# Performance work log

Hardware: AMD Instinct MI355X
Metric: run time of the kernel (lower is better)

The kernel has to match this reference:

```python
import jax, jax.numpy as jnp
from jax import lax

D_MODEL = 1024
BATCH = 8
SEQ = 4096
DEPTH = 4

GRID_W = 64
CTX_LEN = 256
N_MIXERS = 3
D_FF = 2816
EPS = 1e-6
Q_BLOCK = 128
ROPE_THETA = 10000.0
N_MOD = 9

A_HEADS = 8
A_NOPE = 128
A_ROPE = 64
A_V = 128
A_Q_RANK = 384
A_KV_RANK = 256

B_HEADS = 8
B_KV_HEADS = 2
B_HEAD_DIM = 128
B_GROUP = B_HEADS // B_KV_HEADS

C_HEADS = 16
C_HEAD_DIM = 64
C_WIN_ROWS = 8
C_WIN_COLS = 16

N_A_LAYERS = (DEPTH + 2) // 3
N_B_LAYERS = (DEPTH + 1) // 3
N_C_LAYERS = DEPTH // 3


def rmsnorm(x, g):
    xf = x.astype(jnp.float32)
    y = xf * lax.rsqrt(jnp.mean(xf * xf, axis=-1, keepdims=True) + EPS)
    return (y * g.astype(jnp.float32)).astype(x.dtype)


def axial_rope(rows, rot_dim):
    n = rot_dim // 4
    inv_freq = ROPE_THETA ** (-jnp.arange(n, dtype=jnp.float32) / n)
    t = jnp.arange(rows * GRID_W, dtype=jnp.int32)
    r = (t // GRID_W).astype(jnp.float32)
    col = (t % GRID_W).astype(jnp.float32)
    ang = jnp.concatenate([r[:, None] * inv_freq[None, :], col[:, None] * inv_freq[None, :]], axis=-1)
    return jnp.cos(ang), jnp.sin(ang)


def apply_rope(x, cos, sin):
    half = x.shape[-1] // 2
    xf = x.astype(jnp.float32)
    x1, x2 = xf[..., :half], xf[..., half:]
    cs, sn = cos[None, :, None, :], sin[None, :, None, :]
    return jnp.concatenate([x1 * cs - x2 * sn, x2 * cs + x1 * sn], axis=-1).astype(x.dtype)


def blocked_attention(q, k, v, scale):
    b, t, hk, g, dk = q.shape
    nb = t // Q_BLOCK
    qb = jnp.moveaxis(q.reshape(b, nb, Q_BLOCK, hk, g, dk), 1, 0)

    def one_block(qi):
        s = jnp.einsum('bqhgd,bshd->bhgqs', qi, k, preferred_element_type=jnp.float32) * scale
        p = jax.nn.softmax(s, axis=-1).astype(v.dtype)
        return jnp.einsum('bhgqs,bshd->bqhgd', p, v)

    o = lax.map(one_block, qb)
    return jnp.moveaxis(o, 0, 1).reshape(b, t, hk * g * v.shape[-1])


def half_ffn(x, g, shift, scale, gate, w13, w2):
    h = rmsnorm(x, g) * (1 + scale) + shift
    hg, hu = jnp.split(h @ w13, 2, axis=-1)
    return x + 0.5 * gate * ((jax.nn.silu(hg) * hu) @ w2)


def mla_qkv(h, w_in, q_norm_g, kv_norm_g, w_uq, w_ukv, rope, with_q):
    b, t, _ = h.shape
    if with_q:
        proj = h @ w_in
        c_q, rest = proj[..., :A_Q_RANK], proj[..., A_Q_RANK:]
    else:
        rest = h @ w_in[:, A_Q_RANK:]
    c_kv, k_r = rest[..., :A_KV_RANK], rest[..., A_KV_RANK:]
    kv = (rmsnorm(c_kv, kv_norm_g) @ w_ukv).reshape(b, t, A_HEADS, A_NOPE + A_V)
    k_nope, v = kv[..., :A_NOPE], kv[..., A_NOPE:]
    k_r = k_r[:, :, None, :]
    if rope is not None:
        k_r = apply_rope(k_r, *rope)
    k = jnp.concatenate([k_nope, jnp.broadcast_to(k_r, (b, t, A_HEADS, A_ROPE))], axis=-1)
    q = None
    if with_q:
        q = (rmsnorm(c_q, q_norm_g) @ w_uq).reshape(b, t, A_HEADS, A_NOPE + A_ROPE)
        if rope is not None:
            q = jnp.concatenate([q[..., :A_NOPE], apply_rope(q[..., A_NOPE:], *rope)], axis=-1)
    return q, k, v


def mixer_mla(h, hc, w_in, q_norm_g, kv_norm_g, w_uq, w_ukv, w_o, rope, ctx_out):
    scale = (A_NOPE + A_ROPE) ** -0.5
    q, k, v = mla_qkv(h, w_in, q_norm_g, kv_norm_g, w_uq, w_ukv, rope, True)
    qc, kc, vc = mla_qkv(hc, w_in, q_norm_g, kv_norm_g, w_uq, w_ukv, None, ctx_out)
    o_lat = blocked_attention(q[:, :, :, None], jnp.concatenate([kc, k], axis=1),
                              jnp.concatenate([vc, v], axis=1), scale) @ w_o
    o_ctx = None
    if ctx_out:
        o_ctx = blocked_attention(qc[:, :, :, None], kc, vc, scale) @ w_o
    return o_lat, o_ctx


def gqa_qkv(h, w_qkv, q_norm_g, k_norm_g, rope, with_q):
    b, t, _ = h.shape
    qw = B_HEADS * B_HEAD_DIM
    kw = B_KV_HEADS * B_HEAD_DIM
    if with_q:
        proj = h @ w_qkv
        q, rest = proj[..., :qw], proj[..., qw:]
    else:
        rest = h @ w_qkv[:, qw:]
    k = rmsnorm(rest[..., :kw].reshape(b, t, B_KV_HEADS, B_HEAD_DIM), k_norm_g)
    v = rest[..., kw:].reshape(b, t, B_KV_HEADS, B_HEAD_DIM)
    if rope is not None:
        k = apply_rope(k, *rope)
    if with_q:
        q = rmsnorm(q.reshape(b, t, B_HEADS, B_HEAD_DIM), q_norm_g)
        if rope is not None:
            q = apply_rope(q, *rope)
        q = q.reshape(b, t, B_KV_HEADS, B_GROUP, B_HEAD_DIM)
    else:
        q = None
    return q, k, v


def mixer_gqa(h, hc, w_qkv, q_norm_g, k_norm_g, w_o, rope, ctx_out):
    scale = B_HEAD_DIM ** -0.5
    q, k, v = gqa_qkv(h, w_qkv, q_norm_g, k_norm_g, rope, True)
    qc, kc, vc = gqa_qkv(hc, w_qkv, q_norm_g, k_norm_g, None, ctx_out)
    o_lat = blocked_attention(q, jnp.concatenate([kc, k], axis=1),
                              jnp.concatenate([vc, v], axis=1), scale) @ w_o
    o_ctx = None
    if ctx_out:
        o_ctx = blocked_attention(qc, kc, vc, scale) @ w_o
    return o_lat, o_ctx


def mixer_neighbourhood(h, hc, w_qkv, rpb, w_o, ctx_out):
    b, t, _ = h.shape
    rows = t // GRID_W
    kr = min(C_WIN_ROWS, rows)
    hd = C_HEADS * C_HEAD_DIM
    scale = C_HEAD_DIM ** -0.5
    proj = h @ w_qkv
    qg = proj[..., :hd].reshape(b, rows, GRID_W, C_HEADS, C_HEAD_DIM)
    kg = proj[..., hd:2 * hd].reshape(b, rows, GRID_W, C_HEADS, C_HEAD_DIM)
    vg = proj[..., 2 * hd:].reshape(b, rows, GRID_W, C_HEADS, C_HEAD_DIM)
    tc = hc.shape[1]
    if ctx_out:
        pc = hc @ w_qkv
        qc = pc[..., :hd].reshape(b, tc, C_HEADS, C_HEAD_DIM)
        pc = pc[..., hd:]
    else:
        pc = hc @ w_qkv[:, hd:]
    kc = pc[..., :hd].reshape(b, tc, C_HEADS, C_HEAD_DIM)
    vc = pc[..., hd:].reshape(b, tc, C_HEADS, C_HEAD_DIM)

    cols = jnp.arange(GRID_W, dtype=jnp.int32)
    col_start = jnp.clip(cols - C_WIN_COLS // 2, 0, GRID_W - C_WIN_COLS)
    col_idx = col_start[:, None] + jnp.arange(C_WIN_COLS, dtype=jnp.int32)[None, :]
    col_off = col_idx - cols[:, None] + (C_WIN_COLS - 1)

    def one_row(r):
        r0 = jnp.clip(r - kr // 2, 0, rows - kr)
        k_rows = lax.dynamic_slice_in_dim(kg, r0, kr, axis=1)
        v_rows = lax.dynamic_slice_in_dim(vg, r0, kr, axis=1)
        k_win = k_rows[:, :, col_idx]
        v_win = v_rows[:, :, col_idx]
        q_r = lax.dynamic_index_in_dim(qg, r, axis=1, keepdims=False)
        s_loc = jnp.einsum('bqhd,bkqwhd->bhqkw', q_r, k_win, preferred_element_type=jnp.float32) * scale
        row_off = r0 + jnp.arange(kr, dtype=jnp.int32) - r + (C_WIN_ROWS - 1)
        bias = rpb[:, row_off[:, None, None], col_off[None, :, :]]
        s_loc = s_loc + jnp.transpose(bias, (0, 2, 1, 3)).astype(jnp.float32)[None]
        s_ctx = jnp.einsum('bqhd,bchd->bhqc', q_r, kc, preferred_element_type=jnp.float32) * scale
        s = jnp.concatenate([s_ctx, s_loc.reshape(b, C_HEADS, GRID_W, kr * C_WIN_COLS)], axis=-1)
        p = jax.nn.softmax(s, axis=-1).astype(vg.dtype)
        p_ctx = p[..., :tc]
        p_loc = p[..., tc:].reshape(b, C_HEADS, GRID_W, kr, C_WIN_COLS)
        return (jnp.einsum('bhqc,bchd->bqhd', p_ctx, vc)
                + jnp.einsum('bhqkw,bkqwhd->bqhd', p_loc, v_win))

    o = lax.map(one_row, jnp.arange(rows, dtype=jnp.int32))
    o_lat = jnp.moveaxis(o, 0, 1).reshape(b, t, hd) @ w_o
    o_ctx = None
    if ctx_out:
        o_ctx = blocked_attention(qc[:, :, :, None], kc, vc, scale) @ w_o
    return o_lat, o_ctx


def _dense(k, shape, fan_in, gain=1.0):
    return jax.random.normal(k, shape, jnp.float32) * (gain * fan_in ** -0.5)


def _gain(k, shape):
    return 1.0 + 0.02 * jax.random.normal(k, shape, jnp.float32)


def setup_inputs(seed: int = 0) -> dict:
    key = jax.random.key(seed)
    ks = jax.random.split(key, 32)
    D = D_MODEL
    return {
        'x': jax.random.normal(ks[0], (BATCH, SEQ, D), jnp.float32),
        'c': jax.random.normal(ks[1], (BATCH, D), jnp.float32),
        'ctx': jax.random.normal(ks[2], (BATCH, CTX_LEN, D), jnp.float32),
        'c_ctx': jax.random.normal(ks[3], (D,), jnp.float32),
        'norm_g': _gain(ks[4], (DEPTH, 3, D)),
        'w_mod': _dense(ks[5], (DEPTH, D, N_MOD * D), D, 0.5),
        'b_mod': 0.02 * jax.random.normal(ks[6], (DEPTH, N_MOD * D), jnp.float32),
        'ffn1_w13': _dense(ks[7], (DEPTH, D, 2 * D_FF), D),
        'ffn1_w2': _dense(ks[8], (DEPTH, D_FF, D), D_FF),
        'ffn2_w13': _dense(ks[9], (DEPTH, D, 2 * D_FF), D),
        'ffn2_w2': _dense(ks[10], (DEPTH, D_FF, D), D_FF),
        'a_w_in': _dense(ks[11], (N_A_LAYERS, D, A_Q_RANK + A_KV_RANK + A_ROPE), D),
        'a_q_norm': _gain(ks[12], (N_A_LAYERS, A_Q_RANK)),
        'a_kv_norm': _gain(ks[13], (N_A_LAYERS, A_KV_RANK)),
        'a_w_uq': _dense(ks[14], (N_A_LAYERS, A_Q_RANK, A_HEADS * (A_NOPE + A_ROPE)), A_Q_RANK),
        'a_w_ukv': _dense(ks[15], (N_A_LAYERS, A_KV_RANK, A_HEADS * (A_NOPE + A_V)), A_KV_RANK),
        'a_w_o': _dense(ks[16], (N_A_LAYERS, A_HEADS * A_V, D), A_HEADS * A_V),
        'b_w_qkv': _dense(ks[17], (N_B_LAYERS, D, (B_HEADS + 2 * B_KV_HEADS) * B_HEAD_DIM), D),
        'b_q_norm': _gain(ks[18], (N_B_LAYERS, B_HEAD_DIM)),
        'b_k_norm': _gain(ks[19], (N_B_LAYERS, B_HEAD_DIM)),
        'b_w_o': _dense(ks[20], (N_B_LAYERS, B_HEADS * B_HEAD_DIM, D), B_HEADS * B_HEAD_DIM),
        'c_w_qkv': _dense(ks[21], (N_C_LAYERS, D, 3 * C_HEADS * C_HEAD_DIM), D),
        'c_rpb': 0.1 * jax.random.normal(ks[22], (N_C_LAYERS, C_HEADS, 2 * C_WIN_ROWS - 1, 2 * C_WIN_COLS - 1), jnp.float32),
        'c_w_o': _dense(ks[23], (N_C_LAYERS, C_HEADS * C_HEAD_DIM, D), C_HEADS * C_HEAD_DIM),
        'final_norm_g': _gain(ks[24], (D,)),
    }


def reference(x, c, ctx, c_ctx, norm_g, w_mod, b_mod, ffn1_w13, ffn1_w2, ffn2_w13, ffn2_w2,
              a_w_in, a_q_norm, a_kv_norm, a_w_uq, a_w_ukv, a_w_o,
              b_w_qkv, b_q_norm, b_k_norm, b_w_o,
              c_w_qkv, c_rpb, c_w_o, final_norm_g):
    rows = x.shape[1] // GRID_W
    rope_a = axial_rope(rows, A_ROPE)
    rope_b = axial_rope(rows, B_HEAD_DIM)
    xc = ctx
    sc = jax.nn.silu(c)[:, None, :]
    scc = jax.nn.silu(c_ctx)
    for i in range(DEPTH):
        ctx_out = i < DEPTH - 1
        m = jnp.split(sc @ w_mod[i] + b_mod[i], N_MOD, axis=-1)
        mc = jnp.split(scc @ w_mod[i] + b_mod[i], N_MOD, axis=-1)
        x = half_ffn(x, norm_g[i, 0], m[0], m[1], m[2], ffn1_w13[i], ffn1_w2[i])
        xc = half_ffn(xc, norm_g[i, 0], mc[0], mc[1], mc[2], ffn1_w13[i], ffn1_w2[i])
        h = rmsnorm(x, norm_g[i, 1]) * (1 + m[4]) + m[3]
        hc = rmsnorm(xc, norm_g[i, 1]) * (1 + mc[4]) + mc[3]
# ... rest of the reference not shown
```

## Files before the change

### kernel.hip

```cpp
#include <hip/hip_runtime.h>
#include <hip/hip_bf16.h>
#include <hip/hip_cooperative_groups.h>
#include <cstdio>
#include <cstdint>
namespace cg = cooperative_groups;
typedef unsigned short bf16_t;
constexpr int DM = 1024, NB = 8, SEQ = 4096, ML = NB * SEQ, CTXL = 256, MC = NB * CTXL, MT = ML + MC, DFF = 2816, DEPTH = 4;
constexpr float EPS = 1e-6f;
constexpr float LOG2_THETA = 13.287712379549449f;
constexpr size_t MiB = 1u << 20;
constexpr size_t WS_MOD = 1 * MiB, WS_SS = 3 * MiB, WS_GM = 5 * MiB, WS_SWUP = 6 * MiB, WS_SWPR = 8 * MiB, WS_XC = 9 * MiB, WS_W = 17 * MiB, WS_XN = 174 * MiB, WS_TMP = 242 * MiB, WS_END = 532 * MiB;
constexpr size_t T_XG2 = 188 * MiB;
constexpr size_t W_LAYER = 17301504, W_13A = 0, W_2A = 5767168, W_13B = 8650752, W_2B = 14417920;
constexpr size_t W_MX = 69206016, W_ASZ = 2949120, W_A_IN = 0, W_A_UQ = 786432, W_A_UKV = 1376256, W_A_O = 1900544;
constexpr size_t W_MXB = W_MX + 2 * W_ASZ, W_B_QKV = 0, W_B_O = 1572864;
constexpr size_t W_MXC = W_MXB + 2621440, W_C_QKV = 0, W_C_O = 3145728;
static_assert(W_MXC + 4194304 == 81920000 && WS_W + 81920000ull * 2 <= WS_XN, "weight map");
constexpr size_t T_ACT = 0;
constexpr size_t T_AQ = 0, T_ACQN = 102 * MiB, T_ACKVN = 128 * MiB, T_AKR = 146 * MiB, T_AKV = 152 * MiB, T_APROJ = 152 * MiB;
constexpr size_t T_PROJ = 0;
static_assert(WS_TMP + T_AKV + (size_t)MT * 2048 * 2 <= WS_END && WS_TMP + (size_t)MT * 3072 * 2 <= WS_END, "tmp map");
constexpr int LDS_BYTES = 147456;

struct KP { const float* in[25]; float* out; unsigned char* ws; };
// ... 115 lines not shown
        for (int bj = 0; bj < 2; ++bj)
#pragma unroll
            for (int n = 0; n < 2; ++n) bv[bj][n] = SS ? *(const f32x4*)(SW + (size_t)mb * ldsw + col0 + bj * HALF + 4 * n) : (f32x4){0.f, 0.f, 0.f, 0.f};
#pragma unroll
        for (int ai = 0; ai < 2; ++ai)
#pragma unroll
            for (int m = 0; m < 4; ++m) { const int row = row0 + ai * HALF + m * 16; bf16_t* rowp = O + (size_t)row * ldc + col0;
                const float rstd = SS ? __builtin_amdgcn_rsqf(SS[row] * (1.0f / 1024.0f) + NEPS) : 1.0f;
#pragma unroll
                for (int bj = 0; bj < 2; ++bj) { const f32x4 v0 = acc[ai][bj][m][0] * rstd + bv[bj][0], v1 = acc[ai][bj][m][1] * rstd + bv[bj][1];
                    u32x4 w; w.x = cvt_pk_bf16(v0[0], v0[1]); w.y = cvt_pk_bf16(v0[2], v0[3]); w.z = cvt_pk_bf16(v1[0], v1[1]); w.w = cvt_pk_bf16(v1[2], v1[3]);
                    *(u32x4*)(rowp + bj * HALF) = w; } }
    }
};
struct EpiRes {
    static constexpr bool PERM = false, AFTER_DRAIN = false;
    int l, s;
    __device__ __forceinline__ void operator()(const f32x4 (&acc)[2][2][4][2], const Unit& u, int wr, int wc, int fr, int fq) const {
        const auto kp = KARGS(); unsigned char* ws = kp->ws;
        const bool first = (l == 0 && s == 2);
        float* dstL = kp->out; float* dstC = (float*)(ws + WS_XC);
        const float* srcL = first ? kp->in[0] : dstL; const float* srcC = first ? kp->in[2] : dstC;
        const float* gate = (const float*)(ws + WS_MOD) + (size_t)l * 9 * 9216 + (s == 2 ? 2 : (s == 9 ? 5 : 8)) * 1024; const float f = s == 9 ? 1.0f : 0.5f;
        const int nxt = s == 2 ? l * 3 + 1 : (s == 9 ? l * 3 + 2 : l * 3 + 3);
        const float* gm = nxt < 12 ? (const float*)(ws + WS_GM) + (size_t)nxt * 9 * 1024 : nullptr;
        bf16_t* XG = s == 9 ? (bf16_t*)(ws + WS_TMP + T_XG2) : (bf16_t*)(ws + WS_XN); float* SS = (float*)(ws + WS_SS) + (size_t)(nxt < 12 ? nxt : 0) * MT;
        const int pm = u.pm; const int mb = pm < 128 ? (pm >> 4) : 8;
        const float* src = pm < 128 ? srcL + (size_t)pm * 256 * 1024 : srcC + (size_t)(pm - 128) * 256 * 1024;
        float* dst = pm < 128 ? dstL + (size_t)pm * 256 * 1024 : dstC + (size_t)(pm - 128) * 256 * 1024;
        const float* gp = gate + (size_t)mb * 9216;
        const int col0 = u.pn * BM + wc * 32 + 4 * fq;
        f32x4 gv[2][2], gmv[2][2];
#pragma unroll
        for (int bj = 0; bj < 2; ++bj)
#pragma unroll
            for (int n = 0; n < 2; ++n) { gv[bj][n] = *(const f32x4*)(gp + col0 + bj * HALF + n * 16) * f;
                gmv[bj][n] = gm ? *(const f32x4*)(gm + (size_t)mb * 1024 + col0 + bj * HALF + n * 16) : (f32x4){0.f, 0.f, 0.f, 0.f}; }
#pragma unroll
        for (int ai = 0; ai < 2; ++ai)
#pragma unroll
            for (int m = 0; m < 4; ++m) { const int r = ai * HALF + wr * 64 + m * 16 + fr; const size_t off = (size_t)r * 1024 + col0; float ss = 0.f;
#pragma unroll
                for (int bj = 0; bj < 2; ++bj)
#pragma unroll
                    for (int n = 0; n < 2; ++n) { const f32x4 b = *(const f32x4*)(src + off + bj * HALF + n * 16);
                        const f32x4 o = b + gv[bj][n] * acc[ai][bj][m][n];
                        *(f32x4*)(dst + off + bj * HALF + n * 16) = o;
                        if (gm) { ss += (o[0] * o[0] + o[1] * o[1]) + (o[2] * o[2] + o[3] * o[3]); const f32x4 xg = o * gmv[bj][n];
                            u32x2 w; w.x = cvt_pk_bf16(xg[0], xg[1]); w.y = cvt_pk_bf16(xg[2], xg[3]);
                            *(u32x2*)(XG + (size_t)pm * 256 * 1024 + off + bj * HALF + n * 16) = w; } }
                if (gm) { ss += __shfl_xor(ss, 16); ss += __shfl_xor(ss, 32);
                    if (fq == 0) __hip_atomic_fetch_add(SS + pm * 256 + r, ss, __ATOMIC_RELAXED, __HIP_MEMORY_SCOPE_AGENT); } }
    }
};
template <class Epi, class Sched, bool ALIGN_EPI = false, bool SP2 = false>
__device__ __forceinline__ void gemm_phase(PG8_LAS unsigned char* lds, const Gemm g, const Sched& S, const Epi& E) {
    int tid_ = threadIdx.x; asm volatile("" : "+v"(tid_)); const int tid = tid_, wid = __builtin_amdgcn_readfirstlane(tid >> 6), lane = tid & 63, wr = wid >> 2, wc = wid & 3, fr = lane & 15, fq = lane >> 4;
    const int K = g.K;
    unsigned voffA[2], voffB[2];
#pragma unroll
    for (int i = 0; i < 2; ++i) { int R, C; stage_rc(tid * 16 + i * 8192, R, C); const int Rb = Epi::PERM ? ((R & ~31) + perm32(R & 31)) : R;
        voffA[i] = (unsigned)(R * K + C) * 2u; voffB[i] = (unsigned)(Rb * K + C) * 2u; }
    const size_t kstep = (size_t)(BK * 2);
    const size_t hstep = (size_t)HALF * K * 2;
    const size_t tstep = 2 * hstep;
// ... 114 lines not shown
using f32x16 = __attribute__((ext_vector_type(16))) float;
using u32x4  = __attribute__((ext_vector_type(4))) unsigned;
#define SBAR() __builtin_amdgcn_sched_barrier(0)
__device__ __forceinline__ int crow(int r, int hi) { return (r & 3) + 8 * (r >> 2) + 4 * hi; }
__device__ __forceinline__ unsigned cvtpk(float lo, float hi) { unsigned r; asm volatile("v_cvt_pk_bf16_f32 %0, %1, %2" : "=v"(r) : "v"(lo), "v"(hi)); return r; }
__device__ __forceinline__ bf16x8 ld8(const bf16_t* p) { return *reinterpret_cast<const bf16x8*>(p); }
__device__ __forceinline__ unsigned short f2bf1(float f) { unsigned u = __builtin_bit_cast(unsigned, f); return (unsigned short)((u + 0x7fffu + ((u >> 16) & 1u)) >> 16); }

struct AUnit {
  const bf16_t* q;
  const bf16_t* k1c; const bf16_t* k1l;
  const bf16_t* k2c; const bf16_t* k2l;
  const bf16_t* vc; const bf16_t* vl;
  bf16_t* o;
  int nt, nctx; float C;
  int R0, klo; const float* rpb;
};

__device__ __forceinline__ void partialSM(f32x16& p0, f32x16& p1, float& m_reg, float& mn, float& alpha, const float C, const float thr) {
  float pmax = p0[0];
#pragma unroll
  for (int r = 1; r < 16; ++r) pmax = fmaxf(pmax, p0[r]);
#pragma unroll
  for (int r = 0; r < 16; ++r) pmax = fmaxf(pmax, p1[r]);
  { auto rr = __builtin_amdgcn_permlane32_swap(__float_as_uint(pmax), __float_as_uint(pmax), false, false);
    pmax = fmaxf(__uint_as_float(rr[0]), __uint_as_float(rr[1])); }
  if (__builtin_expect(__all(pmax - m_reg <= thr), 1)) { mn = m_reg; alpha = 1.f; }
  else { mn = fmaxf(m_reg, pmax); alpha = __builtin_amdgcn_exp2f((m_reg - mn) * C); m_reg = mn; }
  float mnC = -mn * C;
#pragma unroll
// ... 76 lines not shown
  __syncthreads();
  int qrow = 0, qcol = 0, r0w = 0, cs = 0;
  if constexpr (MODE == 1) {
    if (u.nt > u.nctx) { for (int e = tid; e < 15 * 128; e += 512) { const int ro = e >> 7, d = (e & 127) - 64; T[e] = (d >= -15 && d <= 15) ? 8.0f * u.rpb[ro * 31 + d + 15] : 0.f; } }
    qrow = u.R0 + (wid >> 1); qcol = (wid & 1) * 32 + r32;
    r0w = qrow - 4; r0w = r0w < 0 ? 0 : (r0w > 56 ? 56 : r0w);
    cs = qcol - 8; cs = cs < 0 ? 0 : (cs > 48 ? 48 : cs);
  }
  const float C = u.C, thr = 8.0f * 1.4426950408889634f / C;
  float m_reg = -1e30f, l_reg = 0; f32x16 o[NO] = {}; bf16x8 qr[NDR];
  char* qlds = lds + OFF_Q + wid * 4096 + lane * 16;
  const bf16_t* Qw = u.q + (unsigned)((wid * 32 + r32) * LDQ + hi * 8);
#pragma unroll
  for (int d0 = 0; d0 < NDR; ++d0) qr[d0] = ld8(Qw + d0 * 16);
  if constexpr (DK == 192) {
#pragma unroll
    for (int d0 = 0; d0 < 4; ++d0) *reinterpret_cast<bf16x8*>(qlds + d0 * 1024) = ld8(Qw + (8 + d0) * 16); }
  const int sr = tid >> 4, sc = (tid & 15) * 8, sr6 = tid >> 3, sc6 = (tid & 7) * 8;
  const unsigned kof = (DK >= 128 ? (unsigned)(sr * LDK1 + sc) : (unsigned)(sr6 * LDK1 + sc6)) * 2u, k2of = (unsigned)(sr6 * LDK2 + sc6) * 2u, vof = (DV == 128 ? (unsigned)(sr * LDV + sc) : (unsigned)(sr6 * LDV + sc6)) * 2u;
  const int vb0 = (int)(uintptr_t)V_lds + v_rd_base(lane);
  struct { bf16x8 k0, k1, k2, v0, v1; } st[SD];
#define TILEP(bc, bl, ld, j) ((const char*)((j) < u.nctx ? (bc) + (long)(j) * 64 * (ld) : (bl) + (long)((j) - u.nctx) * 64 * (ld)))
#define LDB(base, off) (*reinterpret_cast<const bf16x8*>((base) + (off)))
#define SLOAD(i, j) do { const char* kp_ = TILEP(u.k1c, u.k1l, LDK1, j); const char* vp_ = TILEP(u.vc, u.vl, LDV, j); \
    if constexpr (DK >= 128) { st[i].k0 = LDB(kp_, kof); st[i].k1 = LDB(kp_ + 32 * LDK1 * 2, kof); } \
    if constexpr (DK == 192) { const char* k2_ = TILEP(u.k2c, u.k2l, LDK2, j); st[i].k2 = LDB(k2_, k2of); } \
    if constexpr (DK == 64) { st[i].k0 = LDB(kp_, kof); } \
    if constexpr (DV == 128) { st[i].v0 = LDB(vp_, vof); st[i].v1 = LDB(vp_ + 32 * LDV * 2, vof); } \
    else { st[i].v0 = LDB(vp_, vof); } } while (0)
#define SWRITE(b, i) do { \
    if constexpr (DV == 128) { *(bf16x8*)(V_lds + (b) * VBYT + v_st<DV>(sr, sc)) = st[i].v0; *(bf16x8*)(V_lds + (b) * VBYT + v_st<DV>(32 + sr, sc)) = st[i].v1; } \
    else { *(bf16x8*)(V_lds + (b) * VBYT + v_st<DV>(sr6, sc6)) = st[i].v0; } \
// ... 60 lines not shown
#ifndef REP_ATTN
#define REP_ATTN 1
#endif
#ifndef REP_UP
#define REP_UP 1
#endif
#ifndef REP_NORM
#define REP_NORM 1
#endif
#ifndef REP_PLAIN
#define REP_PLAIN 1
#endif
#ifndef EXTRA_SYNCS
#define EXTRA_SYNCS 0
#endif
#ifndef REP_PRO
#define REP_PRO 1
#endif
#ifndef REP_PRE
#define REP_PRE 1
#endif
#ifndef REP_A1
#define REP_A1 1
#endif

#define LAS __attribute__((address_space(3)))
typedef float f32x4 __attribute__((ext_vector_type(4)));
typedef unsigned u32x4v __attribute__((ext_vector_type(4)));
typedef unsigned u32x2v __attribute__((ext_vector_type(2)));

// ... 201 lines not shown
    for (int i = 0; i < 4; ++i) invf[i] = __builtin_amdgcn_exp2f(-(float)((sub * 4 + i) & 15) * (LOG2_THETA / 16.0f));
    for (int row = gw; row < ML; row += NGW) {
        bf16_t* qp = Q + (size_t)row * 1536 + head * 192 + 128 + sub * 4;
        const u32x2v a = *(const u32x2v*)qp, b = *(const u32x2v*)(qp + 32);
        const float x1[4] = {bflo(a.x), bfhi(a.x), bflo(a.y), bfhi(a.y)}, x2[4] = {bflo(b.x), bfhi(b.x), bflo(b.y), bfhi(b.y)};
        const int t = row & 4095; const float pos = (float)(sub < 4 ? (t >> 6) : (t & 63));
        float o1[4], o2[4];
#pragma unroll
        for (int i = 0; i < 4; ++i) { const float ang = pos * invf[i]; const float cs = __cosf(ang), sn = __sinf(ang);
            o1[i] = x1[i] * cs - x2[i] * sn; o2[i] = x2[i] * cs + x1[i] * sn; }
        u32x2v w1, w2; w1.x = pk2(o1[0], o1[1]); w1.y = pk2(o1[2], o1[3]); w2.x = pk2(o2[0], o2[1]); w2.y = pk2(o2[2], o2[3]);
        *(u32x2v*)qp = w1; *(u32x2v*)(qp + 32) = w2;
    }
}
__device__ __forceinline__ void gqa_normrope_phase(bf16_t* PROJ, const float* gq, const float* gk, int gw, int NGW, int lane) {
    const float invf = __builtin_amdgcn_exp2f(-(float)(lane & 31) * (LOG2_THETA / 32.0f));
    for (int row = gw; row < MT; row += NGW) {
        bf16_t* pr = PROJ + (size_t)row * 1536;
        const bool lat = row < ML; const int t = row & 4095; const float pos = (float)(lane < 32 ? (t >> 6) : (t & 63));
        const float ang = pos * invf; const float cs = lat ? __cosf(ang) : 1.0f, sn = lat ? __sinf(ang) : 0.0f;
#pragma unroll 2
        for (int hh = 0; hh < 10; ++hh) {
            bf16_t* hp = pr + hh * 128; const float* g = hh < 8 ? gq : gk;
            const float x1 = bf2f(hp[lane]), x2 = bf2f(hp[64 + lane]);
            const float rstd = __builtin_amdgcn_rsqf(wave_sum(x1 * x1 + x2 * x2) * (1.0f / 128.0f) + EPS);
            const float y1 = x1 * rstd * g[lane], y2 = x2 * rstd * g[64 + lane];
            hp[lane] = (bf16_t)f2bf(y1 * cs - y2 * sn); hp[64 + lane] = (bf16_t)f2bf(y2 * cs + y1 * sn);
        }
    }
}

__device__ __forceinline__ void attn_phase(int kind, const KP& p, int jm, char* lds, int G) {
    unsigned char* ws = p.ws; bf16_t* XN = (bf16_t*)(ws + WS_XN);
    const int bid = blockIdx.x;
#if AEN & 1
    if (kind == 0) {
        const bf16_t* Q = (const bf16_t*)(ws + WS_TMP + T_AQ); const bf16_t* KV = (const bf16_t*)(ws + WS_TMP + T_AKV); const bf16_t* KR = (const bf16_t*)(ws + WS_TMP + T_AKR);
        const int nlat = 1024, ntot = nlat + 64;
        for (int uidx = bid; uidx < ntot; uidx += G) {
            att::AUnit u; int b, h; size_t qrow;
            if (uidx < nlat) { const int rnd = uidx / G, xcd = bid & 7, slot = bid >> 3; const int pair = rnd * 16 + xcd * 2 + (slot >> 4); b = pair >> 3; h = pair & 7; qrow = (size_t)b * SEQ + (size_t)(slot & 15) * 256; u.nt = 68; }
            else { const int c = uidx - nlat; b = c >> 3; h = c & 7; qrow = (size_t)ML + (size_t)b * CTXL; u.nt = 4; }
            const size_t crow0 = (size_t)ML + (size_t)b * CTXL, lrow0 = (size_t)b * SEQ;
            u.q = Q + qrow * 1536 + h * 192;
            u.k1c = KV + crow0 * 2048 + h * 256; u.k1l = KV + lrow0 * 2048 + h * 256;
            u.k2c = KR + crow0 * 64; u.k2l = KR + lrow0 * 64;
            u.vc = u.k1c + 128; u.vl = u.k1l + 128;
            u.o = XN + qrow * 1024 + h * 128; u.nctx = 4; u.C = 0.07216878364870322f * 1.4426950408889634f;
            u.R0 = 0; u.klo = 0; u.rpb = nullptr;
            att::attn_unit<192, 128, 0, 1, 1536, 2048, 64, 2048, 1024>(u, lds);
        }
    }
#endif
#if AEN & 2
    if (kind == 1) {
        const bf16_t* PR = (const bf16_t*)(ws + WS_TMP + T_PROJ);
        const int nlat = 1024, ntot = nlat + 64;
        for (int uidx = bid; uidx < ntot; uidx += G) {
            att::AUnit u; int b, h; size_t qrow;
            if (uidx < nlat) { const int rnd = uidx / G, xcd = bid & 7, slot = bid >> 3; const int pair = rnd * 16 + xcd * 2 + (slot >> 4); b = pair >> 3; h = pair & 7; qrow = (size_t)b * SEQ + (size_t)(slot & 15) * 256; u.nt = 68; }
            else { const int c = uidx - nlat; b = c >> 3; h = c & 7; qrow = (size_t)ML + (size_t)b * CTXL; u.nt = 4; }
            const int kvh = h >> 2;
            const size_t crow0 = (size_t)ML + (size_t)b * CTXL, lrow0 = (size_t)b * SEQ;
            u.q = PR + qrow * 1536 + h * 128;
            u.k1c = PR + crow0 * 1536 + 1024 + kvh * 128; u.k1l = PR + lrow0 * 1536 + 1024 + kvh * 128;
            u.k2c = nullptr; u.k2l = nullptr;
            u.vc = u.k1c + 256; u.vl = u.k1l + 256;
            u.o = XN + qrow * 1024 + h * 128; u.nctx = 4; u.C = 0.08838834764831845f * 1.4426950408889634f;
            u.R0 = 0; u.klo = 0; u.rpb = nullptr;
            att::attn_unit<128, 128, 0, 2, 1536, 1536, 64, 1536, 1024>(u, lds);
        }
    }
#endif
#if AEN & 4
    if (kind == 2) {
        const bf16_t* PR = (const bf16_t*)(ws + WS_TMP + T_PROJ);
        const float* rpb = p.in[22] + (size_t)jm * 16 * 15 * 31;
        const int nlat = 2048, ntot = nlat + 128;
        for (int uidx = bid; uidx < ntot; uidx += G) {
            att::AUnit u; int b, h; size_t qrow; u.R0 = 0; u.klo = 0;
            if (uidx < nlat) { const int rnd = uidx / G, xcd = bid & 7, slot = bid >> 3; const int pair = rnd * 16 + xcd * 2 + (slot >> 4); b = pair >> 4; h = pair & 15;
                const int R0 = (slot & 15) * 4; qrow = (size_t)b * SEQ + (size_t)R0 * 64;
                int klo = R0 - 4; klo = klo < 0 ? 0 : (klo > 56 ? 56 : klo);
                int khi = R0 - 1; khi = khi < 0 ? 0 : (khi > 56 ? 56 : khi); khi += 7;
                if (((khi - klo + 1) & 1) != 0) { if (khi < 63) ++khi; else --klo; }
                u.R0 = R0; u.klo = klo; u.nt = 4 + (khi - klo + 1); }
            else { const int c = uidx - nlat; b = c >> 4; h = c & 15; qrow = (size_t)ML + (size_t)b * CTXL; u.nt = 4; }
            const size_t crow0 = (size_t)ML + (size_t)b * CTXL, lrow0 = (size_t)b * SEQ + (size_t)u.klo * 64;
            u.q = PR + qrow * 3072 + h * 64;
            u.k1c = PR + crow0 * 3072 + 1024 + h * 64; u.k1l = PR + lrow0 * 3072 + 1024 + h * 64;
            u.k2c = nullptr; u.k2l = nullptr;
            u.vc = u.k1c + 1024; u.vl = u.k1l + 1024;
            u.o = XN + qrow * 1024 + h * 64; u.nctx = 4; u.C = 0.125f * 1.4426950408889634f;
            u.rpb = rpb + (size_t)h * 15 * 31;
            att::attn_unit<64, 64, 1, 2, 3072, 3072, 64, 3072, 1024>(u, lds);
        }
    }
#endif
}

#define XB_TMO      128
#define XB_XCNT(j)  (256  + 64 * (j))
#define XB_XSUB(j)  (1280 + 64 * (j))
#define XB_XGEN(j)  (2304 + 64 * (j))
#define XB_TOP      3328
#define XB_TOPGEN   3392
#define XCD_BAR_WORDS 3456
#define XB_SPIN_CAP (1u << 18)

// ... 82 lines not shown
    for (int rep_ = 0; rep_ < REP_PRE; ++rep_) {
    if (ACTIVE()) { int tl_ = threadIdx.x; asm volatile("" : "+v"(tl_)); pre_phase(p, lds, tl_, tl_ & 63, __builtin_amdgcn_readfirstlane(tl_ >> 6), G); }
    SEAM(); }
    for (int l = 0; l < DEPTH; ++l) {
        const int kind = l % 3, jm = l / 3;
        const float* modl = MOD + (size_t)l * 9 * 9216;
        bf16_t* WL = Wb + (size_t)l * W_LAYER;
        for (int s = 0; s < 13; ++s) {
            int type;
            switch (s) {
            case 1: case 11: type = T_UP; break;
            case 2: case 9: case 12: type = T_RES; break;
            case 4: type = T_PLAIN; break;
            case 5: type = kind == 0 ? T_ELT_A1 : (kind == 1 ? T_ELT_B : T_SKIP); break;
            case 6: type = kind == 0 ? T_PLAIN : T_SKIP; break;
            case 7: type = kind == 0 ? T_ELT_A2 : T_SKIP; break;
            case 8: type = T_ATTN; break;
            default: type = T_SKIP; break;
            }
            if (type == T_SKIP) continue;
            if (ACTIVE()) {
                int tl_ = threadIdx.x; asm volatile("" : "+v"(tl_)); const int lane = tl_ & 63; const int gw = blockIdx.x * 8 + __builtin_amdgcn_readfirstlane(tl_ >> 6);
                switch (type) {
#if EN & 2
                case T_UP: { const int half = s == 1 ? 0 : 1;
                    pg8::Gemm g{half ? (const bf16_t*)(tmp + T_XG2) : XN, WL + (half ? W_13B : W_13A), MT, 2 * DFF, DM}; pg8::StaticOrder S; S.init(MT, 2 * DFF, G, (int)blockIdx.x, DM, 0);
                    pg8::EpiSwiglu E{l, half};
                    pg8::gemm_phase<pg8::EpiSwiglu, pg8::StaticOrder, true, true>(lds, g, S, E); } break;
#endif
#if EN & 4
                case T_RES: { const bf16_t* gA; const bf16_t* gB; int gK;
                    if (s == 9) { gA = XN; gK = 1024; gB = kind == 0 ? Wb + W_MX + (size_t)jm * W_ASZ + W_A_O : (kind == 1 ? Wb + W_MXB + W_B_O : Wb + W_MXC + W_C_O); }
                    else { gA = (const bf16_t*)(tmp + T_ACT); gK = DFF; gB = WL + (s == 2 ? W_2A : W_2B); }
                    pg8::Gemm g{gA, gB, MT, DM, gK}; pg8::StaticOrder S; S.init(MT, DM, G, (int)blockIdx.x, gK, 0);
                    pg8::EpiRes E{l, s};
                    pg8::gemm_phase<pg8::EpiRes, pg8::StaticOrder, true, true>(lds, g, S, E); } break;
#endif
#if EN & 8
                case T_PLAIN: {
                    const int ngem = s == 6 ? 2 : 1;
                    for (int gi = 0; gi < ngem; ++gi) {
                        const bf16_t* gA; const bf16_t* gB; int gN, gK; bf16_t* gO; int ssidx = -1;
                        if (s == 4) { gA = XN; gK = 1024; ssidx = l * 3 + 1;
                            if (kind == 0)      { gB = Wb + W_MX + (size_t)jm * W_ASZ + W_A_IN; gN = 768; gO = (bf16_t*)(tmp + T_APROJ); }
                            else if (kind == 1) { gB = Wb + W_MXB + W_B_QKV; gN = 1536; gO = (bf16_t*)(tmp + T_PROJ); }
                            else                { gB = Wb + W_MXC + W_C_QKV; gN = 3072; gO = (bf16_t*)(tmp + T_PROJ); } }
                        else if (gi == 0) { gA = (const bf16_t*)(tmp + T_ACQN); gB = Wb + W_MX + (size_t)jm * W_ASZ + W_A_UQ; gN = 1536; gK = 384; gO = (bf16_t*)(tmp + T_AQ); }
                        else { gA = (const bf16_t*)(tmp + T_ACKVN); gB = Wb + W_MX + (size_t)jm * W_ASZ + W_A_UKV; gN = 2048; gK = 256; gO = (bf16_t*)(tmp + T_AKV); }
                        pg8::Gemm g{gA, gB, MT, gN, gK}; pg8::StaticOrder S; S.init(MT, gN, G, (int)blockIdx.x, gK, 0);
                        pg8::EpiBf16N E{gO, gN, ssidx, l};
                        pg8::gemm_phase<pg8::EpiBf16N, pg8::StaticOrder, true, true>(lds, g, S, E);
                        __syncthreads();
                    } } break;
#endif
#if EN & 16
                case T_ELT_A1: mla_norm_phase((const bf16_t*)(tmp + T_APROJ), p.in[12] + (size_t)jm * 384, p.in[13] + (size_t)jm * 256,
                                              (bf16_t*)(tmp + T_ACQN), (bf16_t*)(tmp + T_ACKVN), (bf16_t*)(tmp + T_AKR), gw, NGW, lane); break;
                case T_ELT_A2: mla_qrope_phase((bf16_t*)(tmp + T_AQ), gw, NGW, lane); break;
                case T_ELT_B: gqa_normrope_phase((bf16_t*)(tmp + T_PROJ), p.in[18] + (size_t)jm * 128, p.in[19] + (size_t)jm * 128, gw, NGW, lane); break;
#endif
#if EN & 32
                case T_ATTN: attn_phase(kind, p, jm, (char*)lds_raw, G); break;
#endif
                default: break;
                }
            }
            SEAM();
            { const int nrep_ = (type == T_ATTN) ? REP_ATTN : (type == T_UP) ? REP_UP : (type == T_PLAIN) ? REP_PLAIN : (type == T_ELT_A1) ? REP_A1 : 1;
              if (repc + 1 < nrep_) { ++repc; --s; } else repc = 0; }
        }
    }
    for (int es_ = 0; es_ < EXTRA_SYNCS; ++es_) { XcdBarrier bar_; bar_.bar = (unsigned*)KARGS()->ws + 4096; bar_.x = xb_xcc_id(); bar_.st = (volatile LAS unsigned*)(lds + 131072 + 320) + 8; xcd_barrier(bar_); }
    if (ACTIVE()) { int tl_ = threadIdx.x; asm volatile("" : "+v"(tl_)); final_norm_phase(p.out, p.in[24], blockIdx.x * 8 + __builtin_amdgcn_readfirstlane(tl_ >> 6), NGW, tl_ & 63); }
#undef SEAM
#undef ACTIVE
}

extern "C" void kernel_launch(void* const* d_in, const int* in_sizes, int n_in, void* d_out, int out_size, void* d_ws, size_t ws_size, hipStream_t stream) {
    static int grid = 0;
    if (grid == 0) {
        if (n_in != 25 || out_size != ML * DM || ws_size < WS_END) { fprintf(stderr, "kernel_launch: unexpected shapes: n_in %d out %d ws %zu (need %zu)\n", n_in, out_size, ws_size, (size_t)WS_END); grid = -1; return; }
        int dev = 0, cus = 0, per_cu = 0;
        hipGetDevice(&dev); hipDeviceGetAttribute(&cus, hipDeviceAttributeMultiprocessorCount, dev);
// ... 17 lines not shown
```

Before: 9.844 ms.

## Skip last-layer context rows, fuse MLA q-rope into attention, vectorize epilogues

In the last layer, the context-stream work is dropped: the context-row GEMMs (second FFN, output projection, q up-projection) and the context attention units no longer run, because their outputs are never used. The separate MLA q-rope elementwise phase is removed and the rotary embedding is applied to the decoupled q part inside the attention unit when it loads q. The GQA norm+rope phase is rewritten to use vectorized 4-element loads and shuffles, and the residual epilogue switches to a permuted column layout with 8 contiguous floats per lane and wider bf16 stores. These changes cut redundant GEMM rows, one grid-wide phase with its sync, and memory transactions, at the cost of more complex per-lane indexing and extra rope math inside attention.

```diff
diff --git a/kernel.hip b/kernel.hip
--- a/kernel.hip
+++ b/kernel.hip
@@ -153,41 +153,42 @@
     }
 };
 struct EpiRes {
-    static constexpr bool PERM = false, AFTER_DRAIN = false;
-    int l, s;
+    static constexpr bool PERM = true, AFTER_DRAIN = false;
+    int l, s_in;
     __device__ __forceinline__ void operator()(const f32x4 (&acc)[2][2][4][2], const Unit& u, int wr, int wc, int fr, int fq) const {
         const auto kp = KARGS(); unsigned char* ws = kp->ws;
+        const bool skipn = (s_in & 16) != 0; const int s = s_in & 15;
         const bool first = (l == 0 && s == 2);
         float* dstL = kp->out; float* dstC = (float*)(ws + WS_XC);
         const float* srcL = first ? kp->in[0] : dstL; const float* srcC = first ? kp->in[2] : dstC;
         const float* gate = (const float*)(ws + WS_MOD) + (size_t)l * 9 * 9216 + (s == 2 ? 2 : (s == 9 ? 5 : 8)) * 1024; const float f = s == 9 ? 1.0f : 0.5f;
         const int nxt = s == 2 ? l * 3 + 1 : (s == 9 ? l * 3 + 2 : l * 3 + 3);
-        const float* gm = nxt < 12 ? (const float*)(ws + WS_GM) + (size_t)nxt * 9 * 1024 : nullptr;
+        const float* gm = (nxt < 12 && !skipn) ? (const float*)(ws + WS_GM) + (size_t)nxt * 9 * 1024 : nullptr;
         bf16_t* XG = s == 9 ? (bf16_t*)(ws + WS_TMP + T_XG2) : (bf16_t*)(ws + WS_XN); float* SS = (float*)(ws + WS_SS) + (size_t)(nxt < 12 ? nxt : 0) * MT;
         const int pm = u.pm; const int mb = pm < 128 ? (pm >> 4) : 8;
         const float* src = pm < 128 ? srcL + (size_t)pm * 256 * 1024 : srcC + (size_t)(pm - 128) * 256 * 1024;
         float* dst = pm < 128 ? dstL + (size_t)pm * 256 * 1024 : dstC + (size_t)(pm - 128) * 256 * 1024;
         const float* gp = gate + (size_t)mb * 9216;
-        const int col0 = u.pn * BM + wc * 32 + 4 * fq;
+        const int col0 = u.pn * BM + wc * 32 + 8 * fq;
         f32x4 gv[2][2], gmv[2][2];
 #pragma unroll
         for (int bj = 0; bj < 2; ++bj)
 #pragma unroll
-            for (int n = 0; n < 2; ++n) { gv[bj][n] = *(const f32x4*)(gp + col0 + bj * HALF + n * 16) * f;
-                gmv[bj][n] = gm ? *(const f32x4*)(gm + (size_t)mb * 1024 + col0 + bj * HALF + n * 16) : (f32x4){0.f, 0.f, 0.f, 0.f}; }
+            for (int n = 0; n < 2; ++n) { gv[bj][n] = *(const f32x4*)(gp + col0 + bj * HALF + n * 4) * f;
+                gmv[bj][n] = gm ? *(const f32x4*)(gm + (size_t)mb * 1024 + col0 + bj * HALF + n * 4) : (f32x4){0.f, 0.f, 0.f, 0.f}; }
 #pragma unroll
         for (int ai = 0; ai < 2; ++ai)
 #pragma unroll
             for (int m = 0; m < 4; ++m) { const int r = ai * HALF + wr * 64 + m * 16 + fr; const size_t off = (size_t)r * 1024 + col0; float ss = 0.f;
 #pragma unroll
-                for (int bj = 0; bj < 2; ++bj)
-#pragma unroll
-                    for (int n = 0; n < 2; ++n) { const f32x4 b = *(const f32x4*)(src + off + bj * HALF + n * 16);
-                        const f32x4 o = b + gv[bj][n] * acc[ai][bj][m][n];
-                        *(f32x4*)(dst + off + bj * HALF + n * 16) = o;
-                        if (gm) { ss += (o[0] * o[0] + o[1] * o[1]) + (o[2] * o[2] + o[3] * o[3]); const f32x4 xg = o * gmv[bj][n];
-                            u32x2 w; w.x = cvt_pk_bf16(xg[0], xg[1]); w.y = cvt_pk_bf16(xg[2], xg[3]);
-                            *(u32x2*)(XG + (size_t)pm * 256 * 1024 + off + bj * HALF + n * 16) = w; } }
+                for (int bj = 0; bj < 2; ++bj) {
+                    const f32x4 b0 = *(const f32x4*)(src + off + bj * HALF), b1 = *(const f32x4*)(src + off + bj * HALF + 4);
+                    const f32x4 o0 = b0 + gv[bj][0] * acc[ai][bj][m][0], o1 = b1 + gv[bj][1] * acc[ai][bj][m][1];
+                    *(f32x4*)(dst + off + bj * HALF) = o0; *(f32x4*)(dst + off + bj * HALF + 4) = o1;
+                    if (gm) { ss += ((o0[0] * o0[0] + o0[1] * o0[1]) + (o0[2] * o0[2] + o0[3] * o0[3])) + ((o1[0] * o1[0] + o1[1] * o1[1]) + (o1[2] * o1[2] + o1[3] * o1[3]));
+                        const f32x4 x0 = o0 * gmv[bj][0], x1 = o1 * gmv[bj][1];
+                        u32x4 w; w.x = cvt_pk_bf16(x0[0], x0[1]); w.y = cvt_pk_bf16(x0[2], x0[3]); w.z = cvt_pk_bf16(x1[0], x1[1]); w.w = cvt_pk_bf16(x1[2], x1[3]);
+                        *(u32x4*)(XG + (size_t)pm * 256 * 1024 + off + bj * HALF) = w; } }
                 if (gm) { ss += __shfl_xor(ss, 16); ss += __shfl_xor(ss, 32);
                     if (fq == 0) __hip_atomic_fetch_add(SS + pm * 256 + r, ss, __ATOMIC_RELAXED, __HIP_MEMORY_SCOPE_AGENT); } }
     }
@@ -332,6 +333,7 @@
   const bf16_t* vc; const bf16_t* vl;
   bf16_t* o;
   int nt, nctx; float C;
+  int rope, qpos0;
   int R0, klo; const float* rpb;
 };
 
@@ -438,8 +440,15 @@
 #pragma unroll
   for (int d0 = 0; d0 < NDR; ++d0) qr[d0] = ld8(Qw + d0 * 16);
   if constexpr (DK == 192) {
-#pragma unroll
-    for (int d0 = 0; d0 < 4; ++d0) *reinterpret_cast<bf16x8*>(qlds + d0 * 1024) = ld8(Qw + (8 + d0) * 16); }
+    bf16x8 f0 = ld8(Qw + 8 * 16), f1 = ld8(Qw + 9 * 16), f2 = ld8(Qw + 10 * 16), f3 = ld8(Qw + 11 * 16);
+    if (u.rope) { const int t = u.qpos0 + wid * 32 + r32; const float pr = (float)(t >> 6), pc = (float)(t & 63);
+#pragma unroll
+      for (int e = 0; e < 8; ++e) { const float invf = __builtin_amdgcn_exp2f(-(float)(8 * hi + e) * (13.287712379549449f / 16.0f));
+        { const float ang = pr * invf, cs = __cosf(ang), sn = __sinf(ang); const float x1 = __builtin_bit_cast(float, (unsigned)(unsigned short)f0[e] << 16), x2 = __builtin_bit_cast(float, (unsigned)(unsigned short)f2[e] << 16);
+          f0[e] = (short)f2bf1(x1 * cs - x2 * sn); f2[e] = (short)f2bf1(x2 * cs + x1 * sn); }
+        { const float ang = pc * invf, cs = __cosf(ang), sn = __sinf(ang); const float x1 = __builtin_bit_cast(float, (unsigned)(unsigned short)f1[e] << 16), x2 = __builtin_bit_cast(float, (unsigned)(unsigned short)f3[e] << 16);
+          f1[e] = (short)f2bf1(x1 * cs - x2 * sn); f3[e] = (short)f2bf1(x2 * cs + x1 * sn); } } }
+    *reinterpret_cast<bf16x8*>(qlds) = f0; *reinterpret_cast<bf16x8*>(qlds + 1024) = f1; *reinterpret_cast<bf16x8*>(qlds + 2048) = f2; *reinterpret_cast<bf16x8*>(qlds + 3072) = f3; }
   const int sr = tid >> 4, sc = (tid & 15) * 8, sr6 = tid >> 3, sc6 = (tid & 7) * 8;
   const unsigned kof = (DK >= 128 ? (unsigned)(sr * LDK1 + sc) : (unsigned)(sr6 * LDK1 + sc6)) * 2u, k2of = (unsigned)(sr6 * LDK2 + sc6) * 2u, vof = (DV == 128 ? (unsigned)(sr * LDV + sc) : (unsigned)(sr6 * LDV + sc6)) * 2u;
   const int vb0 = (int)(uintptr_t)V_lds + v_rd_base(lane);
@@ -530,6 +539,9 @@
 #ifndef EXTRA_SYNCS
 #define EXTRA_SYNCS 0
 #endif
+#ifndef REP_RES0
+#define REP_RES0 1
+#endif
 #ifndef REP_PRO
 #define REP_PRO 1
 #endif
@@ -761,29 +773,46 @@
     }
 }
 __device__ __forceinline__ void gqa_normrope_phase(bf16_t* PROJ, const float* gq, const float* gk, int gw, int NGW, int lane) {
-    const float invf = __builtin_amdgcn_exp2f(-(float)(lane & 31) * (LOG2_THETA / 32.0f));
+    const int hsel = lane >> 5, part = (lane >> 4) & 1, q = lane & 15, cofs = part * 64 + q * 4;
+    const f32x4 gq4 = *(const f32x4*)(gq + cofs), gk4 = *(const f32x4*)(gk + cofs);
+    float invf[4];
+#pragma unroll
+    for (int e = 0; e < 4; ++e) invf[e] = __builtin_amdgcn_exp2f(-(float)((q * 4 + e) & 31) * (LOG2_THETA / 32.0f));
     for (int row = gw; row < MT; row += NGW) {
-        bf16_t* pr = PROJ + (size_t)row * 1536;
-        const bool lat = row < ML; const int t = row & 4095; const float pos = (float)(lane < 32 ? (t >> 6) : (t & 63));
-        const float ang = pos * invf; const float cs = lat ? __cosf(ang) : 1.0f, sn = lat ? __sinf(ang) : 0.0f;
-#pragma unroll 2
-        for (int hh = 0; hh < 10; ++hh) {
-            bf16_t* hp = pr + hh * 128; const float* g = hh < 8 ? gq : gk;
-            const float x1 = bf2f(hp[lane]), x2 = bf2f(hp[64 + lane]);
-            const float rstd = __builtin_amdgcn_rsqf(wave_sum(x1 * x1 + x2 * x2) * (1.0f / 128.0f) + EPS);
-            const float y1 = x1 * rstd * g[lane], y2 = x2 * rstd * g[64 + lane];
-            hp[lane] = (bf16_t)f2bf(y1 * cs - y2 * sn); hp[64 + lane] = (bf16_t)f2bf(y2 * cs + y1 * sn);
+        bf16_t* pr = PROJ + (size_t)row * 1536 + hsel * 128 + cofs;
+        u32x2v raw[5];
+#pragma unroll
+        for (int i = 0; i < 5; ++i) raw[i] = *(const u32x2v*)(pr + i * 256);
+        const bool lat = row < ML; const int t = row & 4095; const float pos = (float)(q < 8 ? (t >> 6) : (t & 63));
+        float cs[4], sn[4];
+#pragma unroll
+        for (int e = 0; e < 4; ++e) { const float ang = pos * invf[e]; cs[e] = lat ? __cosf(ang) : 1.0f; sn[e] = lat ? __sinf(ang) : 0.0f; }
+#pragma unroll
+        for (int i = 0; i < 5; ++i) {
+            float x[4] = {bflo(raw[i].x), bfhi(raw[i].x), bflo(raw[i].y), bfhi(raw[i].y)};
+            float ss = (x[0] * x[0] + x[1] * x[1]) + (x[2] * x[2] + x[3] * x[3]);
+#pragma unroll
+            for (int o = 1; o < 32; o <<= 1) ss += __shfl_xor(ss, o);
+            const float rstd = __builtin_amdgcn_rsqf(ss * (1.0f / 128.0f) + EPS);
+            const f32x4 g4 = i < 4 ? gq4 : gk4;
+            float y[4], ov[4];
+#pragma unroll
+            for (int e = 0; e < 4; ++e) y[e] = x[e] * rstd * g4[e];
+#pragma unroll
+            for (int e = 0; e < 4; ++e) { const float other = __shfl_xor(y[e], 16); ov[e] = part == 0 ? (y[e] * cs[e] - other * sn[e]) : (y[e] * cs[e] + other * sn[e]); }
+            u32x2v w; w.x = pk2(ov[0], ov[1]); w.y = pk2(ov[2], ov[3]);
+            *(u32x2v*)(pr + i * 256) = w;
         }
     }
 }
 
-__device__ __forceinline__ void attn_phase(int kind, const KP& p, int jm, char* lds, int G) {
+__device__ __forceinline__ void attn_phase(int kind, const KP& p, int jm, char* lds, int G, bool ctx_out) {
     unsigned char* ws = p.ws; bf16_t* XN = (bf16_t*)(ws + WS_XN);
     const int bid = blockIdx.x;
 #if AEN & 1
     if (kind == 0) {
         const bf16_t* Q = (const bf16_t*)(ws + WS_TMP + T_AQ); const bf16_t* KV = (const bf16_t*)(ws + WS_TMP + T_AKV); const bf16_t* KR = (const bf16_t*)(ws + WS_TMP + T_AKR);
-        const int nlat = 1024, ntot = nlat + 64;
+        const int nlat = 1024, ntot = ctx_out ? nlat + 64 : nlat;
         for (int uidx = bid; uidx < ntot; uidx += G) {
             att::AUnit u; int b, h; size_t qrow;
             if (uidx < nlat) { const int rnd = uidx / G, xcd = bid & 7, slot = bid >> 3; const int pair = rnd * 16 + xcd * 2 + (slot >> 4); b = pair >> 3; h = pair & 7; qrow = (size_t)b * SEQ + (size_t)(slot & 15) * 256; u.nt = 68; }
@@ -794,7 +823,7 @@
             u.k2c = KR + crow0 * 64; u.k2l = KR + lrow0 * 64;
             u.vc = u.k1c + 128; u.vl = u.k1l + 128;
             u.o = XN + qrow * 1024 + h * 128; u.nctx = 4; u.C = 0.07216878364870322f * 1.4426950408889634f;
-            u.R0 = 0; u.klo = 0; u.rpb = nullptr;
+            u.R0 = 0; u.klo = 0; u.rpb = nullptr; u.rope = uidx < nlat ? 1 : 0; u.qpos0 = (int)(qrow & 4095);
             att::attn_unit<192, 128, 0, 1, 1536, 2048, 64, 2048, 1024>(u, lds);
         }
     }
@@ -802,7 +831,7 @@
 #if AEN & 2
     if (kind == 1) {
         const bf16_t* PR = (const bf16_t*)(ws + WS_TMP + T_PROJ);
-        const int nlat = 1024, ntot = nlat + 64;
+        const int nlat = 1024, ntot = ctx_out ? nlat + 64 : nlat;
         for (int uidx = bid; uidx < ntot; uidx += G) {
             att::AUnit u; int b, h; size_t qrow;
             if (uidx < nlat) { const int rnd = uidx / G, xcd = bid & 7, slot = bid >> 3; const int pair = rnd * 16 + xcd * 2 + (slot >> 4); b = pair >> 3; h = pair & 7; qrow = (size_t)b * SEQ + (size_t)(slot & 15) * 256; u.nt = 68; }
@@ -814,7 +843,7 @@
             u.k2c = nullptr; u.k2l = nullptr;
             u.vc = u.k1c + 256; u.vl = u.k1l + 256;
             u.o = XN + qrow * 1024 + h * 128; u.nctx = 4; u.C = 0.08838834764831845f * 1.4426950408889634f;
-            u.R0 = 0; u.klo = 0; u.rpb = nullptr;
+            u.R0 = 0; u.klo = 0; u.rpb = nullptr; u.rope = 0; u.qpos0 = 0;
             att::attn_unit<128, 128, 0, 2, 1536, 1536, 64, 1536, 1024>(u, lds);
         }
     }
@@ -823,7 +852,7 @@
     if (kind == 2) {
         const bf16_t* PR = (const bf16_t*)(ws + WS_TMP + T_PROJ);
         const float* rpb = p.in[22] + (size_t)jm * 16 * 15 * 31;
-        const int nlat = 2048, ntot = nlat + 128;
+        const int nlat = 2048, ntot = ctx_out ? nlat + 128 : nlat;
         for (int uidx = bid; uidx < ntot; uidx += G) {
             att::AUnit u; int b, h; size_t qrow; u.R0 = 0; u.klo = 0;
             if (uidx < nlat) { const int rnd = uidx / G, xcd = bid & 7, slot = bid >> 3; const int pair = rnd * 16 + xcd * 2 + (slot >> 4); b = pair >> 4; h = pair & 15;
@@ -839,7 +868,7 @@
             u.k2c = nullptr; u.k2l = nullptr;
             u.vc = u.k1c + 1024; u.vl = u.k1l + 1024;
             u.o = XN + qrow * 1024 + h * 64; u.nctx = 4; u.C = 0.125f * 1.4426950408889634f;
-            u.rpb = rpb + (size_t)h * 15 * 31;
+            u.rpb = rpb + (size_t)h * 15 * 31; u.rope = 0; u.qpos0 = 0;
             att::attn_unit<64, 64, 1, 2, 3072, 3072, 64, 3072, 1024>(u, lds);
         }
     }
@@ -952,7 +981,6 @@
             case 4: type = T_PLAIN; break;
             case 5: type = kind == 0 ? T_ELT_A1 : (kind == 1 ? T_ELT_B : T_SKIP); break;
             case 6: type = kind == 0 ? T_PLAIN : T_SKIP; break;
-            case 7: type = kind == 0 ? T_ELT_A2 : T_SKIP; break;
             case 8: type = T_ATTN; break;
             default: type = T_SKIP; break;
             }
@@ -962,7 +990,8 @@
                 switch (type) {
 #if EN & 2
                 case T_UP: { const int half = s == 1 ? 0 : 1;
-                    pg8::Gemm g{half ? (const bf16_t*)(tmp + T_XG2) : XN, WL + (half ? W_13B : W_13A), MT, 2 * DFF, DM}; pg8::StaticOrder S; S.init(MT, 2 * DFF, G, (int)blockIdx.x, DM, 0);
+                    const int Mrows = (l == DEPTH - 1 && half) ? ML : MT;
+                    pg8::Gemm g{half ? (const bf16_t*)(tmp + T_XG2) : XN, WL + (half ? W_13B : W_13A), Mrows, 2 * DFF, DM}; pg8::StaticOrder S; S.init(Mrows, 2 * DFF, G, (int)blockIdx.x, DM, 0);
                     pg8::EpiSwiglu E{l, half};
                     pg8::gemm_phase<pg8::EpiSwiglu, pg8::StaticOrder, true, true>(lds, g, S, E); } break;
 #endif
@@ -970,8 +999,9 @@
                 case T_RES: { const bf16_t* gA; const bf16_t* gB; int gK;
                     if (s == 9) { gA = XN; gK = 1024; gB = kind == 0 ? Wb + W_MX + (size_t)jm * W_ASZ + W_A_O : (kind == 1 ? Wb + W_MXB + W_B_O : Wb + W_MXC + W_C_O); }
                     else { gA = (const bf16_t*)(tmp + T_ACT); gK = DFF; gB = WL + (s == 2 ? W_2A : W_2B); }
-                    pg8::Gemm g{gA, gB, MT, DM, gK}; pg8::StaticOrder S; S.init(MT, DM, G, (int)blockIdx.x, gK, 0);
-                    pg8::EpiRes E{l, s};
+                    const int Mrows = (l == DEPTH - 1 && s >= 9) ? ML : MT;
+                    pg8::Gemm g{gA, gB, Mrows, DM, gK}; pg8::StaticOrder S; S.init(Mrows, DM, G, (int)blockIdx.x, gK, 0);
+                    pg8::EpiRes E{l, s | (repc > 0 ? 16 : 0)};
                     pg8::gemm_phase<pg8::EpiRes, pg8::StaticOrder, true, true>(lds, g, S, E); } break;
 #endif
 #if EN & 8
@@ -985,7 +1015,8 @@
                             else                { gB = Wb + W_MXC + W_C_QKV; gN = 3072; gO = (bf16_t*)(tmp + T_PROJ); } }
                         else if (gi == 0) { gA = (const bf16_t*)(tmp + T_ACQN); gB = Wb + W_MX + (size_t)jm * W_ASZ + W_A_UQ; gN = 1536; gK = 384; gO = (bf16_t*)(tmp + T_AQ); }
                         else { gA = (const bf16_t*)(tmp + T_ACKVN); gB = Wb + W_MX + (size_t)jm * W_ASZ + W_A_UKV; gN = 2048; gK = 256; gO = (bf16_t*)(tmp + T_AKV); }
-                        pg8::Gemm g{gA, gB, MT, gN, gK}; pg8::StaticOrder S; S.init(MT, gN, G, (int)blockIdx.x, gK, 0);
+                        const int Mrows = (l == DEPTH - 1 && s == 6 && gi == 0) ? ML : MT;
+                        pg8::Gemm g{gA, gB, Mrows, gN, gK}; pg8::StaticOrder S; S.init(Mrows, gN, G, (int)blockIdx.x, gK, 0);
                         pg8::EpiBf16N E{gO, gN, ssidx, l};
                         pg8::gemm_phase<pg8::EpiBf16N, pg8::StaticOrder, true, true>(lds, g, S, E);
                         __syncthreads();
@@ -998,13 +1029,13 @@
                 case T_ELT_B: gqa_normrope_phase((bf16_t*)(tmp + T_PROJ), p.in[18] + (size_t)jm * 128, p.in[19] + (size_t)jm * 128, gw, NGW, lane); break;
 #endif
 #if EN & 32
-                case T_ATTN: attn_phase(kind, p, jm, (char*)lds_raw, G); break;
+                case T_ATTN: attn_phase(kind, p, jm, (char*)lds_raw, G, l < DEPTH - 1); break;
 #endif
                 default: break;
                 }
             }
             SEAM();
-            { const int nrep_ = (type == T_ATTN) ? REP_ATTN : (type == T_UP) ? REP_UP : (type == T_PLAIN) ? REP_PLAIN : (type == T_ELT_A1) ? REP_A1 : 1;
+            { const int nrep_ = (type == T_ATTN) ? REP_ATTN : (type == T_UP) ? REP_UP : (type == T_PLAIN) ? REP_PLAIN : (type == T_ELT_A1) ? REP_A1 : (type == T_RES && l == 0 && s == 2) ? REP_RES0 : 1;
               if (repc + 1 < nrep_) { ++repc; --s; } else repc = 0; }
         }
     }
```

After: 9.440 ms. 4.1% less time.
